# Optimization experiments

Measured on AMD Instinct MI355X. Metric: run time of the kernel, lower is better.

## Reference

```python
import jax, jax.numpy as jnp
from jax import lax

D_MODEL = 1024
BATCH = 8
SEQ = 2048
DEPTH = 1
DEC_BATCH = 128
DEC_SEQ = 4

A_HEAD = 64
A_HEADS = 8
A_WIDTH = A_HEADS * A_HEAD
A_RANK_W = 64
A_RANK_A = 64
A_RANK_G = 128
A_PROJ = 3 * A_WIDTH + A_RANK_W + A_RANK_A + A_RANK_G
A_LNX_EPS = 64e-5
B_HEADS = 4
B_HEAD = 128
B_WIDTH = B_HEADS * B_HEAD
CONV_K = 4
CONV_CH = 3 * B_WIDTH
B_PROJ = CONV_CH + 2 * B_HEADS + B_WIDTH
DELTA_CHUNK = 64
GATE_COLS = 2 * D_MODEL
IN_COLS = A_PROJ + B_PROJ + GATE_COLS
D_FF = 2816
RMS_EPS = 1e-6


F32 = jnp.float32


def _rms(x, w):
    x32 = x.astype(F32)
    y = x32 * lax.rsqrt(jnp.mean(x32 * x32, axis=-1, keepdims=True) + RMS_EPS) * w.astype(F32)
    return y.astype(x.dtype)


def _swiglu(x, wg, wu, wd):
    return (jax.nn.silu(x @ wg) * (x @ wu)) @ wd


def _l2norm(t):
    return t * lax.rsqrt(jnp.sum(t * t, axis=-1, keepdims=True) + 1e-6)


def _rwkv7(pa, s_shift, s_state, mu, w0, w2, a0, a2, g2, k_k, k_a, r_k, lnx_w, lnx_b):
    Bn, T, _ = pa.shape
    pa32 = pa.astype(F32)
    prev = jnp.concatenate([s_shift.astype(F32)[:, None], pa32[:, :-1]], axis=1)
    pm = pa32 + (prev - pa32) * mu.astype(F32)
    splits = (A_WIDTH, A_WIDTH + A_RANK_W, 2 * A_WIDTH + A_RANK_W,
              3 * A_WIDTH + A_RANK_W, 3 * A_WIDTH + A_RANK_W + A_RANK_A)
    r, wd, k, v, ad, gd = jnp.split(pm, splits, axis=-1)
    w_log = -jax.nn.softplus(-(w0.astype(F32) + jnp.tanh(wd) @ w2.astype(F32))) - 0.5
    decay = jnp.exp(-jnp.exp(w_log))
    a = jax.nn.sigmoid(a0.astype(F32) + ad @ a2.astype(F32))
    g = jax.nn.sigmoid(gd) @ g2.astype(F32)
    hs = lambda t: t.reshape(Bn, T, A_HEADS, A_HEAD)
    kk = hs(k * k_k.astype(F32))
    kk = kk / jnp.maximum(jnp.sqrt(jnp.sum(kk * kk, axis=-1, keepdims=True)), 1e-12)
    k = k * (1.0 + (a - 1.0) * k_a.astype(F32))
    r_h, k_h, v_h, a_h, d_h = hs(r), hs(k), hs(v), hs(a), hs(decay)

    def step(S, inp):
        r_t, d_t, k_t, v_t, kk_t, a_t = inp
        sa = jnp.einsum('bhvk,bhk->bhv', S, -kk_t)
        S = (S * d_t[:, :, None, :] + sa[..., None] * (kk_t * a_t)[:, :, None, :]
             + v_t[..., None] * k_t[:, :, None, :])
        return S, jnp.einsum('bhvk,bhk->bhv', S, r_t)

    xs = tuple(jnp.moveaxis(t, 1, 0) for t in (r_h, d_h, k_h, v_h, kk, a_h))
    S_fin, o = lax.scan(step, s_state.astype(F32), xs)
    o = jnp.moveaxis(o, 0, 1)
    mean = jnp.mean(o, axis=-1, keepdims=True)
    var = jnp.mean(jnp.square(o - mean), axis=-1, keepdims=True)
    o = ((o - mean) * lax.rsqrt(var + A_LNX_EPS)).reshape(Bn, T, A_WIDTH) * lnx_w.astype(F32) + lnx_b.astype(F32)
    bonus = jnp.sum(r_h * k_h * r_k.astype(F32), axis=-1, keepdims=True) * v_h
    o = (o + bonus.reshape(Bn, T, A_WIDTH)) * g
    return o, S_fin, pa32[:, -1]


def _chunked_gated_delta(q, k, v, beta, g, S0):
    Bn, T, H, DK = q.shape
    DV = v.shape[-1]
    C = min(DELTA_CHUNK, T)
    n = -(-T // C)
    pad = n * C - T

    def blk(t):
        t = jnp.pad(t, [(0, 0), (0, pad)] + [(0, 0)] * (t.ndim - 2))
        t = t.reshape((Bn, n, C) + t.shape[2:])
        return jnp.moveaxis(t, 3, 1)

    q, k, v, beta, g = blk(q), blk(k), blk(v), blk(beta), blk(g)
    gc = jnp.cumsum(g, axis=-1)
    idx = jnp.arange(C)
    incl = idx[:, None] >= idx[None, :]
    strict = idx[:, None] > idx[None, :]
    diff = gc[..., :, None] - gc[..., None, :]
    decay_mat = jnp.where(incl, jnp.exp(jnp.where(incl, diff, 0.0)), 0.0)
    kb = k * beta[..., None]
    A = jnp.where(strict, jnp.einsum('bhnik,bhnjk->bhnij', kb, k) * decay_mat, 0.0)
    M = A + jnp.eye(C, dtype=A.dtype)
    rhs = jnp.concatenate([v * beta[..., None], kb * jnp.exp(gc)[..., None]], axis=-1)
    sol = lax.linalg.triangular_solve(M, rhs, left_side=True, lower=True, unit_diagonal=True)
    u_c, w_c = sol[..., :DV], sol[..., DV:]
    qk = jnp.einsum('bhnik,bhnjk->bhnij', q, k) * decay_mat
    q_dec = q * jnp.exp(gc)[..., None]
    k_dec = k * jnp.exp(gc[..., -1:] - gc)[..., None]
    g_last = jnp.exp(gc[..., -1])

    def step(S, inp):
        u_t, w_t, qk_t, qd_t, kd_t, gl_t = inp
        v_new = u_t - jnp.einsum('bhck,bhkv->bhcv', w_t, S)
        o = jnp.einsum('bhck,bhkv->bhcv', qd_t, S) + jnp.einsum('bhij,bhjv->bhiv', qk_t, v_new)
        S = S * gl_t[..., None, None] + jnp.einsum('bhck,bhcv->bhkv', kd_t, v_new)
        return S, o

    xs = tuple(jnp.moveaxis(t, 2, 0) for t in (u_c, w_c, qk, q_dec, k_dec, g_last))
    S_fin, o = lax.scan(step, S0, xs)
    o = jnp.transpose(o, (1, 0, 3, 2, 4)).reshape(Bn, n * C, H, DV)[:, :T]
    return o, S_fin


def _gated_delta_branch(pb, s_conv, s_state, conv_w, A_log, dt_bias, norm_w):
    Bn, T, _ = pb.shape
    pb = pb.astype(F32)
    qkv = pb[..., :CONV_CH]
    a_in = pb[..., CONV_CH:CONV_CH + B_HEADS]
    b_in = pb[..., CONV_CH + B_HEADS:CONV_CH + 2 * B_HEADS]
    z = pb[..., CONV_CH + 2 * B_HEADS:]
    xp = jnp.concatenate([s_conv.astype(F32), qkv], axis=1)
    cw = conv_w.astype(F32)
    conv = sum(xp[:, i:i + T] * cw[i] for i in range(CONV_K))
    conv = jax.nn.silu(conv)
    new_conv = xp[:, T:]
    q, k, v = jnp.split(conv, 3, axis=-1)
    hs = lambda t: t.reshape(Bn, T, B_HEADS, B_HEAD)
    q = _l2norm(hs(q)) * (B_HEAD ** -0.5)
    k = _l2norm(hs(k))
    v = hs(v)
    beta = jax.nn.sigmoid(b_in)
    g = -jnp.exp(A_log.astype(F32)) * jax.nn.softplus(a_in + dt_bias.astype(F32))
    o, S_fin = _chunked_gated_delta(q, k, v, beta, g, s_state.astype(F32))
    o = o * lax.rsqrt(jnp.mean(o * o, axis=-1, keepdims=True) + RMS_EPS) * norm_w.astype(F32)
    o = o * jax.nn.silu(hs(z))
    return o.reshape(Bn, T, B_WIDTH), S_fin, new_conv


def _layer(x, s_rwkv, s_shift, s_delta, s_conv,
           ffn1_norm, ffn1_w_gate, ffn1_w_up, ffn1_w_down, mix_norm, w_in,
           rwkv_mu, rwkv_w0, rwkv_w2, rwkv_a0, rwkv_a2, rwkv_g2, rwkv_k_k, rwkv_k_a, rwkv_r_k,
           rwkv_lnx_w, rwkv_lnx_b, gdn_conv_w, gdn_A_log, gdn_dt_bias, gdn_norm_w,
           proj_a, proj_b, w_out, ffn2_norm, ffn2_w_gate, ffn2_w_up, ffn2_w_down):
    dt = x.dtype
    h = x + 0.5 * _swiglu(_rms(x, ffn1_norm), ffn1_w_gate, ffn1_w_up, ffn1_w_down)
    u = _rms(h, mix_norm)
    P = u @ w_in
    pa = P[..., :A_PROJ]
    pb = P[..., A_PROJ:A_PROJ + B_PROJ]
    gate_a = P[..., A_PROJ + B_PROJ:A_PROJ + B_PROJ + D_MODEL]
    gate_b = P[..., A_PROJ + B_PROJ + D_MODEL:]
    oa, rwkv_new, shift_new = _rwkv7(pa, s_shift, s_rwkv, rwkv_mu, rwkv_w0, rwkv_w2, rwkv_a0, rwkv_a2,
                                     rwkv_g2, rwkv_k_k, rwkv_k_a, rwkv_r_k, rwkv_lnx_w, rwkv_lnx_b)
    ob, delta_new, conv_new = _gated_delta_branch(pb, s_conv, s_delta, gdn_conv_w, gdn_A_log,
                                                  gdn_dt_bias, gdn_norm_w)
    merged = (jax.nn.sigmoid(gate_a) * (oa.astype(dt) @ proj_a)
              + jax.nn.sigmoid(gate_b) * (ob.astype(dt) @ proj_b))
    h = h + merged @ w_out
    h = h + 0.5 * _swiglu(_rms(h, ffn2_norm), ffn2_w_gate, ffn2_w_up, ffn2_w_down)
    return h, rwkv_new, shift_new, delta_new, conv_new


def setup_inputs(seed: int = 0) -> dict:
    key = jax.random.key(seed)
    ks = iter(jax.random.split(key, 48))
    L, D = DEPTH, D_MODEL

    def nrm(shape, scale):
        return jax.random.normal(next(ks), shape, F32) * scale

    inp = {}
    inp['x_prompt'] = nrm((BATCH, SEQ, D), 1.0)
    inp['x_sample'] = nrm((DEC_BATCH, DEC_SEQ, D), 1.0)
    inp['state_rwkv'] = nrm((L, DEC_BATCH, A_HEADS, A_HEAD, A_HEAD), 0.5)
    inp['state_rwkv_shift'] = nrm((L, DEC_BATCH, A_PROJ), 1.0)
    inp['state_delta'] = nrm((L, DEC_BATCH, B_HEADS, B_HEAD, B_HEAD), 0.1)
    inp['state_conv'] = nrm((L, DEC_BATCH, CONV_K - 1, CONV_CH), 1.0)
    inp['ffn1_norm'] = 1.0 + nrm((L, D), 0.05)
    inp['ffn1_w_gate'] = nrm((L, D, D_FF), D ** -0.5)
    inp['ffn1_w_up'] = nrm((L, D, D_FF), D ** -0.5)
    inp['ffn1_w_down'] = nrm((L, D_FF, D), D_FF ** -0.5)
    inp['mix_norm'] = 1.0 + nrm((L, D), 0.05)
    inp['w_in'] = nrm((L, D, IN_COLS), D ** -0.5)
    inp['rwkv_mu'] = jax.random.uniform(next(ks), (L, A_PROJ), F32)
    inp['rwkv_w0'] = -0.5 + nrm((L, A_WIDTH), 0.5)
    inp['rwkv_w2'] = nrm((L, A_RANK_W, A_WIDTH), A_RANK_W ** -0.5)
    inp['rwkv_a0'] = nrm((L, A_WIDTH), 0.1)
    inp['rwkv_a2'] = nrm((L, A_RANK_A, A_WIDTH), A_RANK_A ** -0.5)
    inp['rwkv_g2'] = nrm((L, A_RANK_G, A_WIDTH), A_RANK_G ** -0.5)
    inp['rwkv_k_k'] = 0.85 + nrm((L, A_WIDTH), 0.05)
    inp['rwkv_k_a'] = 1.0 + nrm((L, A_WIDTH), 0.05)
    inp['rwkv_r_k'] = nrm((L, A_HEADS, A_HEAD), 0.1)
    inp['rwkv_lnx_w'] = 1.0 + nrm((L, A_WIDTH), 0.05)
    inp['rwkv_lnx_b'] = nrm((L, A_WIDTH), 0.01)
    inp['gdn_conv_w'] = nrm((L, CONV_K, CONV_CH), CONV_K ** -0.5)
    inp['gdn_A_log'] = jnp.log(jax.random.uniform(next(ks), (L, B_HEADS), F32, 1.0, 16.0))
    inp['gdn_dt_bias'] = nrm((L, B_HEADS), 0.1)
    inp['gdn_norm_w'] = 1.0 + nrm((L, B_HEAD), 0.05)
    inp['proj_a'] = nrm((L, A_WIDTH, D), A_WIDTH ** -0.5)
    inp['proj_b'] = nrm((L, B_WIDTH, D), B_WIDTH ** -0.5)
    inp['w_out'] = nrm((L, D, D), D ** -0.5)
    inp['ffn2_norm'] = 1.0 + nrm((L, D), 0.05)
    inp['ffn2_w_gate'] = nrm((L, D, D_FF), D ** -0.5)
    inp['ffn2_w_up'] = nrm((L, D, D_FF), D ** -0.5)
    inp['ffn2_w_down'] = nrm((L, D_FF, D), D_FF ** -0.5)
    inp['final_norm'] = 1.0 + nrm((D,), 0.05)
    return inp


def reference(x_prompt, x_sample, state_rwkv, state_rwkv_shift, state_delta, state_conv,
              ffn1_norm, ffn1_w_gate, ffn1_w_up, ffn1_w_down, mix_norm, w_in,
              rwkv_mu, rwkv_w0, rwkv_w2, rwkv_a0, rwkv_a2, rwkv_g2, rwkv_k_k, rwkv_k_a, rwkv_r_k,
              rwkv_lnx_w, rwkv_lnx_b, gdn_conv_w, gdn_A_log, gdn_dt_bias, gdn_norm_w,
              proj_a, proj_b, w_out, ffn2_norm, ffn2_w_gate, ffn2_w_up, ffn2_w_down, final_norm):
# ... rest of the reference not shown
```

## Files before the change

### kernel.hip

```cpp
#include <hip/hip_runtime.h>
#include <cstdio>
#include <cstdint>

#ifndef MK_N_LAUNCHES
#define MK_N_LAUNCHES 1
#endif

#ifndef PROBE_SCAN2
#define PROBE_SCAN2 0
#endif
#ifndef PROBE_MODE
#define PROBE_MODE 0
#endif
#ifndef PROBE_LREP
#define PROBE_LREP -1
#endif
#ifndef PROBE_NX
#define PROBE_NX 4
#endif
#ifndef PROBE_REP
#define PROBE_REP -1
#endif
#define LAS __attribute__((address_space(3)))
#define GAS __attribute__((address_space(1)))
// ... 484 lines not shown
    {
        const int gt = F.bx * NTHREADS + F.tid, NGT = F.G * NTHREADS;
        h16* wab = (h16*)(ws + WS_WAB); h16* w2t = (h16*)(ws + WS_W2T); h16* a2t = (h16*)(ws + WS_A2T); h16* g2t = (h16*)(ws + WS_G2T);
        for (int i = gt; i < 16 * 1024; i += NGT) { const int j = i >> 10, k = i & 1023; const float v = (j < 8) ? a->in[11][(size_t)k * 5896 + PAQ_W + j] * a->in[10][k] : 0.f; wab[i] = __builtin_bit_cast(h16, (_Float16)v); }
        for (int i = gt; i < 512 * 64; i += NGT) { const int n = i >> 6, k = i & 63; w2t[i] = __builtin_bit_cast(h16, (_Float16)a->in[14][k * 512 + n]); a2t[i] = __builtin_bit_cast(h16, (_Float16)a->in[16][k * 512 + n]); }
        for (int i = gt; i < 512 * 128; i += NGT) { const int n = i >> 7, k = i & 127; g2t[i] = __builtin_bit_cast(h16, (_Float16)a->in[17][k * 512 + n]); }
    }
    h16* xh = (h16*)(ws + WS_A); float* ssq0 = (float*)(ws + WS_SSQ0);
    for (int m0 = gw; m0 < M; m0 += 4 * NGW) {
        f32x4 v[4][4];
#pragma unroll
        for (int r = 0; r < 4; ++r) { const int m = m0 + r * NGW; if (m < M) { const float* xrow = (m < MP) ? a->in[0] + (size_t)m * D : a->in[1] + (size_t)(m - MP) * D; const f32x4* xr = (const f32x4*)xrow + F.lane;
#pragma unroll
            for (int j = 0; j < 4; ++j) v[r][j] = xr[64 * j]; } }
#pragma unroll
        for (int r = 0; r < 4; ++r) { const int m = m0 + r * NGW; if (m < M) { u32x2* o8 = (u32x2*)(xh + (size_t)m * D) + F.lane; float s = 0.f;
#pragma unroll
            for (int j = 0; j < 4; ++j) { const f32x4 t = v[r][j]; s += (t.x * t.x + t.y * t.y) + (t.z * t.z + t.w * t.w); u32x2 w; w.x = pkh(t.x, t.y); w.y = pkh(t.z, t.w); o8[64 * j] = w; }
            s = wave_sum(s);
            if (F.lane == 0) ssq0[(size_t)m * 16] = s; } }
    }
}

__device__ __forceinline__ void ab_gemv(KArgs a, Frame& F) {
    const h16* hh = (const h16*)(a->ws + WS_A); const h16* wab = (const h16*)(a->ws + WS_WAB); float* ab = (float*)(a->ws + WS_AB);
    pg8::RowScale rs{(const float*)(a->ws + WS_SSQ1), 16};
    const int gw = F.bx * NWAVES + F.wave, NGW = F.G * NWAVES, n = F.lane & 15, q = F.lane >> 4;
    for (int tile = gw; tile < M / 16; tile += NGW) {
        const h16* ap = hh + (size_t)(tile * 16 + n) * D + 8 * q; const h16* bp = wab + (size_t)n * D + 8 * q;
        f32x4 acc0 = (f32x4){0.f, 0.f, 0.f, 0.f}, acc1 = acc0;
#pragma unroll 8
        for (int st = 0; st < 32; st += 2) {
            const f16x8 a0 = *(const f16x8*)(ap + 32 * st), b0 = *(const f16x8*)(bp + 32 * st), a1 = *(const f16x8*)(ap + 32 * st + 32), b1 = *(const f16x8*)(bp + 32 * st + 32);
            acc0 = __builtin_amdgcn_mfma_f32_16x16x32_f16(a0, b0, acc0, 0, 0, 0); acc1 = __builtin_amdgcn_mfma_f32_16x16x32_f16(a1, b1, acc1, 0, 0, 0);
        }
        if (n < 8) {
#pragma unroll
            for (int i = 0; i < 4; ++i) { const int row = tile * 16 + 4 * q + i; ab[(size_t)row * 8 + n] = (acc0[i] + acc1[i]) * rs(row); }
        }
    }
}

__device__ __forceinline__ void gdn_prep(KArgs a, Frame& F) {
    const h16* PAQ = (const h16*)(a->ws + WS_PAQ); h16* QK = (h16*)(a->ws + WS_A);
    const float* cwp = a->in[23];
    const int lane = F.lane, arr = lane >> 5, c4 = (lane & 31) * 4;
    const int gw = F.bx * NWAVES + F.wave, NGW = F.G * NWAVES;
    for (int item = gw; item < (M / 4) * 4; item += NGW) {
        const int hh = item & 3, run = item >> 2, row0 = 4 * run;
        const int qcol = (arr ? C_GK : C_Q) + hh * 128 + c4, qch = qcol - C_Q;
        f32x4 cwq[4];
#pragma unroll
        for (int i = 0; i < 4; ++i) cwq[i] = *(const f32x4*)(cwp + i * CONVCH + qch);
        const float qscale = arr ? 1.0f : 0.08838834764831845f;
        const h16* pq = PAQ + (size_t)row0 * PAQ_W + qcol;
        f32x4 w0, w1, w2;
        if (row0 >= MP) { const float* sc = a->in[5] + (size_t)((row0 - MP) >> 2) * 3 * CONVCH + qch; w0 = *(const f32x4*)sc; w1 = *(const f32x4*)(sc + CONVCH); w2 = *(const f32x4*)(sc + 2 * CONVCH); }
        else if ((row0 & (SEQ - 1)) == 0) { w0 = w1 = w2 = (f32x4){0.f, 0.f, 0.f, 0.f}; }
        else { w0 = unpk4(*(const u32x2*)(pq - 3 * PAQ_W)); w1 = unpk4(*(const u32x2*)(pq - 2 * PAQ_W)); w2 = unpk4(*(const u32x2*)(pq - PAQ_W)); }
        f32x4 xs[4];
#pragma unroll
        for (int i = 0; i < 4; ++i) xs[i] = unpk4(*(const u32x2*)(pq + (size_t)i * PAQ_W));
#pragma unroll
        for (int i = 0; i < 4; ++i) {
            f32x4 cv = w0 * cwq[0] + w1 * cwq[1] + w2 * cwq[2] + xs[i] * cwq[3];
            cv.x = fsilu(cv.x); cv.y = fsilu(cv.y); cv.z = fsilu(cv.z); cv.w = fsilu(cv.w);
            float ss = (cv.x * cv.x + cv.y * cv.y) + (cv.z * cv.z + cv.w * cv.w);
            ss = row_sum16(ss); ss += __shfl_xor(ss, 16);
            const float sc = __builtin_amdgcn_rsqf(ss + 1e-6f) * qscale;
            cv = cv * sc;
            u32x2 o; o.x = pkh(cv.x, cv.y); o.y = pkh(cv.z, cv.w);
            *(u32x2*)(QK + (size_t)(row0 + i) * D + arr * 512 + hh * 128 + c4) = o;
            w0 = w1; w1 = w2; w2 = xs[i];
        }
    }
    const int gt = F.bx * NTHREADS + F.tid, NGT = F.G * NTHREADS;
    for (int i = gt; i < NB_P * APROJ; i += NGT) { const int bb = i / APROJ, cc = i % APROJ; a->out[O_SHIFT_P + i] = h2f(PAQ[(size_t)(bb * SEQ + SEQ - 1) * PAQ_W + cc]); }
    for (int i = gt; i < NB_S * APROJ; i += NGT) { const int bb = i / APROJ, cc = i % APROJ; a->out[O_SHIFT_S + i] = h2f(PAQ[(size_t)(MP + bb * TS + TS - 1) * PAQ_W + cc]); }
    for (int i = gt; i < NB_P * 3 * CONVCH; i += NGT) { const int bb = i / (3 * CONVCH), r = (i / CONVCH) % 3, cc = i % CONVCH; a->out[O_CONV_P + i] = h2f(PAQ[(size_t)(bb * SEQ + SEQ - 3 + r) * PAQ_W + C_Q + cc]); }
    for (int i = gt; i < NB_S * 3 * CONVCH; i += NGT) { const int bb = i / (3 * CONVCH), r = (i / CONVCH) % 3, cc = i % CONVCH; a->out[O_CONV_S + i] = h2f(PAQ[(size_t)(MP + bb * TS + 1 + r) * PAQ_W + C_Q + cc]); }
}

constexpr int NBLK_P = SEQ / 16, NBLK = NBLK_P + 4;
constexpr int RX_BYTES = 8192, RY_BYTES = 12288, GY_BYTES = 10752;
constexpr int R_X = 0, R_Y = R_X + 2 * RX_BYTES, G_Y = 0;
static_assert(R_Y + 3 * RY_BYTES <= RING_BYTES && G_Y + 2 * GY_BYTES <= RING_BYTES, "scan LDS");

__device__ __forceinline__ int blk_row0(int j, int b, int sgrp) { return (j < NBLK_P) ? b * SEQ + 16 * j : MP + 16 * (4 * sgrp + (j - NBLK_P)); }
#define WG_BAR() do { asm volatile("s_waitcnt lgkmcnt(0)" ::: "memory"); __builtin_amdgcn_s_barrier(); asm volatile("" ::: "memory"); } while (0)

struct RwkvPre { u32x2 cr, cw, ck, ca, pr, pw, pk, pa; };
struct RwkvOps { u32x2 r, d, k, q, b; unsigned v; };
__device__ __forceinline__ RwkvOps rwkv_ld(const LAS unsigned char* Y, int s, int kq, int vi) {
    RwkvOps o; const LAS unsigned char* p = Y + s * 128 + kq * 8;
    o.r = *(const LAS u32x2*)(p); o.d = *(const LAS u32x2*)(p + 2048); o.k = *(const LAS u32x2*)(p + 4096); o.q = *(const LAS u32x2*)(p + 6144); o.b = *(const LAS u32x2*)(p + 8192);
    o.v = *(const LAS unsigned*)(Y + 10240 + s * 128 + vi * 4);
    return o;
}
__device__ __forceinline__ float rwkv_step(h2& S0, h2& S1, const RwkvOps& p) {
    float sa = __builtin_amdgcn_fdot2(S0, u2h(p.q.x), 0.f, false); sa = __builtin_amdgcn_fdot2(S1, u2h(p.q.y), sa, false);
    sa = -row_sum16(sa);
    const h2 sah = bc2(sa), vv = u2h(p.v);
    S0 = __builtin_elementwise_fma(S0, u2h(p.d.x), __builtin_elementwise_fma(vv, u2h(p.k.x), sah * u2h(p.b.x)));
    S1 = __builtin_elementwise_fma(S1, u2h(p.d.y), __builtin_elementwise_fma(vv, u2h(p.k.y), sah * u2h(p.b.y)));
    float o = __builtin_amdgcn_fdot2(S0, u2h(p.r.x), 0.f, false); o = __builtin_amdgcn_fdot2(S1, u2h(p.r.y), o, false);
    return row_sum16(o);
}

__device__ __forceinline__ void rwkv_role(KArgs a, Frame& F, int c, int mode) {
    const bool do_stage = (mode != 6), do_scan = (mode != 5), do_write = (mode < 3);
    const int w = F.wave, lane = F.lane;
    const int b = c >> 4, h = (c >> 1) & 7, half = c & 1;
    const h16* PAQ = (const h16*)(a->ws + WS_PAQ); h16* OB = (h16*)(a->ws + WS_PAQ) + C_Q; float* bon = (float*)(a->ws + WS_BON);
    const float* mu = a->in[12];
    LAS unsigned char* lds = F.lds;
    const int tsl = lane >> 4, kq = lane & 15;
    const int rwA = w & 3;
    const f32x4 mu_r = *(const f32x4*)(mu + C_R + h * 64 + 4 * kq), mu_w = *(const f32x4*)(mu + C_WD + 4 * kq), mu_k = *(const f32x4*)(mu + C_K + h * 64 + 4 * kq), mu_a = *(const f32x4*)(mu + C_AD + 4 * kq);
    const f32x4 kkw = *(const f32x4*)(a->in[18] + h * 64 + 4 * kq);
    const int o_r = C_R + h * 64 + 4 * kq, o_w = C_WD + 4 * kq, o_k = C_K + h * 64 + 4 * kq, o_a = C_AD + 4 * kq;
    const int sA = 4 * rwA + tsl;
    const int sVv = 2 * w + (lane >> 5), vloc = lane & 31, vcolp = C_V + h * 64 + 32 * half + vloc; const float mu_v = mu[vcolp];
    const int kb = 16 * rwA + kq;
    const float w0b = a->in[13][h * 64 + kb], a0b = a->in[15][h * 64 + kb], kab = a->in[19][h * 64 + kb], rkb = a->in[20][h * 64 + kb];
    f16x8 w2f[2], a2f[2];
    { const h16* w2t = (const h16*)(a->ws + WS_W2T) + (size_t)(h * 64 + kb) * 64 + 8 * tsl; const h16* a2t = (const h16*)(a->ws + WS_A2T) + (size_t)(h * 64 + kb) * 64 + 8 * tsl;
      w2f[0] = *(const f16x8*)w2t; w2f[1] = *(const f16x8*)(w2t + 32); a2f[0] = *(const f16x8*)a2t; a2f[1] = *(const f16x8*)(a2t + 32); }
    const int vi = 4 * w + tsl, vrow = 32 * half + vi;
    h2 S0 = (h2){0, 0}, S1 = (h2){0, 0};
    const int sgrp = b;

#define RW_PREFETCH(j) do { const int row_ = b * SEQ + 16 * (j) + sA; const h16* pc_ = PAQ + (size_t)row_ * PAQ_W; const h16* pp_ = pc_ - (((j) == 0 && sA == 0) ? 0 : PAQ_W); \
        pre.cr = *(const u32x2*)(pc_ + o_r); pre.cw = *(const u32x2*)(pc_ + o_w); pre.ck = *(const u32x2*)(pc_ + o_k); pre.ca = *(const u32x2*)(pc_ + o_a); \
        pre.pr = *(const u32x2*)(pp_ + o_r); pre.pw = *(const u32x2*)(pp_ + o_w); pre.pk = *(const u32x2*)(pp_ + o_k); pre.pa = *(const u32x2*)(pp_ + o_a); } while (0)
#define RW_STAGE_A(j, cr, cw, ck, ca, pr, pw, pk, pa) do { \
        LAS unsigned char* X_ = lds + R_X + ((j) & 1) * RX_BYTES; LAS unsigned char* Y_ = lds + R_Y + ((j) % 3) * RY_BYTES; \
        const f32x4 r_ = cr + (pr - cr) * mu_r, w_ = cw + (pw - cw) * mu_w, k_ = ck + (pk - ck) * mu_k, a_ = ca + (pa - ca) * mu_a; \
        { u32x2 t_; t_.x = pkh(r_.x, r_.y); t_.y = pkh(r_.z, r_.w); *(LAS u32x2*)(Y_ + 0 + sA * 128 + kq * 8) = t_; } \
        { u32x2 t_; t_.x = pkh(ftanh(w_.x), ftanh(w_.y)); t_.y = pkh(ftanh(w_.z), ftanh(w_.w)); *(LAS u32x2*)(X_ + 0 + sA * 128 + kq * 8) = t_; } \
        { u32x2 t_; t_.x = pkh(a_.x, a_.y); t_.y = pkh(a_.z, a_.w); *(LAS u32x2*)(X_ + 2048 + sA * 128 + kq * 8) = t_; } \
        *(LAS f32x4*)(X_ + 4096 + sA * 256 + kq * 16) = k_; \
        const f32x4 kkr_ = k_ * kkw; \
        float ss_ = (kkr_.x * kkr_.x + kkr_.y * kkr_.y) + (kkr_.z * kkr_.z + kkr_.w * kkr_.w); \
        ss_ = row_sum16(ss_); \
        const float inv_ = frcp(fmaxf(__builtin_amdgcn_sqrtf(ss_), 1e-12f)); \
        { const f32x4 kn_ = kkr_ * inv_; u32x2 t_; t_.x = pkh(kn_.x, kn_.y); t_.y = pkh(kn_.z, kn_.w); *(LAS u32x2*)(Y_ + 6144 + sA * 128 + kq * 8) = t_; } } while (0)
#define RW_STAGE_V(j, cv, pv) do { LAS unsigned char* Y_ = lds + R_Y + ((j) % 3) * RY_BYTES; \
        const float vl_ = (cv) + ((pv) - (cv)) * mu_v; *(LAS unsigned*)(Y_ + 10240 + sVv * 128 + vloc * 4) = pkh(vl_, vl_); } while (0)
#define RW_STAGE_B(j) do { \
        LAS unsigned char* X_ = lds + R_X + ((j) & 1) * RX_BYTES; LAS unsigned char* Y_ = lds + R_Y + ((j) % 3) * RY_BYTES; \
        f32x4 wacc_ = (f32x4){0.f, 0.f, 0.f, 0.f}, aacc_ = (f32x4){0.f, 0.f, 0.f, 0.f}; \
        _Pragma("unroll") for (int st_ = 0; st_ < 2; ++st_) { \
            const f16x8 ta_ = *(const LAS f16x8*)(X_ + 0 + kq * 128 + tsl * 16 + st_ * 64); \
            const f16x8 aa_ = *(const LAS f16x8*)(X_ + 2048 + kq * 128 + tsl * 16 + st_ * 64); \
            wacc_ = __builtin_amdgcn_mfma_f32_16x16x32_f16(ta_, w2f[st_], wacc_, 0, 0, 0); \
            aacc_ = __builtin_amdgcn_mfma_f32_16x16x32_f16(aa_, a2f[st_], aacc_, 0, 0, 0); } \
        const int row0_ = blk_row0((j), b, sgrp); \
        _Pragma("unroll") for (int i_ = 0; i_ < 4; ++i_) { \
            const int s_ = 4 * tsl + i_; \
            const float dd_ = fexp(-0.60653065971f * fsigmoid(w0b + wacc_[i_])); \
            const float av_ = fsigmoid(a0b + aacc_[i_]); \
            const float kr_ = *(const LAS float*)(X_ + 4096 + s_ * 256 + kb * 4); \
            const float kkv_ = h2f(*(const LAS h16*)(Y_ + 6144 + s_ * 128 + kb * 2)); \
            const float rv_ = h2f(*(const LAS h16*)(Y_ + 0 + s_ * 128 + kb * 2)); \
            const float kp_ = kr_ * (1.0f + (av_ - 1.0f) * kab); \
            *(LAS h16*)(Y_ + 2048 + s_ * 128 + kb * 2) = __builtin_bit_cast(h16, (_Float16)dd_); \
            *(LAS h16*)(Y_ + 4096 + s_ * 128 + kb * 2) = __builtin_bit_cast(h16, (_Float16)kp_); \
            *(LAS h16*)(Y_ + 8192 + s_ * 128 + kb * 2) = __builtin_bit_cast(h16, (_Float16)(kkv_ * av_)); \
            const float bp_ = row_sum16(rv_ * kp_ * rkb); \
            if (do_write && half == 0 && kq == 0) bon[(size_t)(row0_ + s_) * 32 + h * 4 + rwA] = bp_; } } while (0)

    RwkvPre pre; h16 pcv = 0, ppv = 0;
#define RW_PREFETCH_V(j) do { const int row_ = b * SEQ + 16 * (j) + sVv; pcv = PAQ[(size_t)row_ * PAQ_W + vcolp]; ppv = PAQ[(size_t)(row_ - (((j) == 0 && sVv == 0) ? 0 : 1)) * PAQ_W + vcolp]; } while (0)
    if (w < 4) RW_PREFETCH(0);
    RW_PREFETCH_V(0);
    for (int it = 0; it < NBLK_P + 2; ++it) {
        if (do_stage && it < NBLK_P) {
            if (w < 4) {
                const f32x4 cr = unpk4(pre.cr), cw = unpk4(pre.cw), ck = unpk4(pre.ck), ca = unpk4(pre.ca);
                f32x4 pr = unpk4(pre.pr), pw = unpk4(pre.pw), pk = unpk4(pre.pk), pa = unpk4(pre.pa);
                if (it == 0 && sA == 0) { pr = pw = pk = pa = (f32x4){0.f, 0.f, 0.f, 0.f}; }
                RW_STAGE_A(it, cr, cw, ck, ca, pr, pw, pk, pa);
                if (it + 1 < NBLK_P) RW_PREFETCH(it + 1);
            }
            { const float cv = h2f(pcv); float pv = h2f(ppv); if (it == 0 && sVv == 0) pv = 0.f; RW_STAGE_V(it, cv, pv); if (it + 1 < NBLK_P) RW_PREFETCH_V(it + 1); }
        }
        if (do_stage && w >= 4 && it >= 1 && it - 1 < NBLK_P) RW_STAGE_B(it - 1);
        if (do_scan && it >= 2) {
            const int j = it - 2;
            const LAS unsigned char* Y = lds + R_Y + (j % 3) * RY_BYTES;
            float osave = 0.f;
            RwkvOps cur = rwkv_ld(Y, 0, kq, vi);
#pragma unroll
            for (int s = 0; s < 16; ++s) {
                RwkvOps nxt = cur; if (s < 15) nxt = rwkv_ld(Y, s + 1, kq, vi);
                const float o = rwkv_step(S0, S1, cur);
                osave = (kq == s) ? o : osave; cur = nxt;
            }
            if (do_write) OB[(size_t)(b * SEQ + 16 * j + kq) * PAQ_W + h * 64 + vrow] = __builtin_bit_cast(h16, (_Float16)osave); else asm volatile("" :: "v"(osave));
        }
        WG_BAR();
    }
    if (!do_write) { asm volatile("" :: "v"(S0), "v"(S1)); return; }
    { float* sp = a->out + O_RWKV_P + ((size_t)(b * 8 + h)) * 4096 + vrow * 64 + 4 * kq; *(f32x4*)sp = (f32x4){(float)S0.x, (float)S0.y, (float)S1.x, (float)S1.y}; }
    for (int it = 0; it < 6; ++it) {
        if (it < 4) {
            const int j = NBLK_P + it, row0 = blk_row0(j, b, sgrp);
            if (w < 4) {
                const int row = row0 + sA; const h16* pc = PAQ + (size_t)row * PAQ_W;
                const f32x4 cr = unpk4(*(const u32x2*)(pc + o_r)), cw = unpk4(*(const u32x2*)(pc + o_w)), ck = unpk4(*(const u32x2*)(pc + o_k)), ca = unpk4(*(const u32x2*)(pc + o_a));
                f32x4 pr, pw, pk, pa;
                if ((sA & 3) == 0) {
                    const float* sp = a->in[3] + (size_t)((row - MP) >> 2) * APROJ;
                    pr = *(const f32x4*)(sp + o_r); pw = *(const f32x4*)(sp + o_w); pk = *(const f32x4*)(sp + o_k); pa = *(const f32x4*)(sp + o_a);
                } else {
                    const h16* pp = pc - PAQ_W;
                    pr = unpk4(*(const u32x2*)(pp + o_r)); pw = unpk4(*(const u32x2*)(pp + o_w)); pk = unpk4(*(const u32x2*)(pp + o_k)); pa = unpk4(*(const u32x2*)(pp + o_a));
                }
                RW_STAGE_A(j, cr, cw, ck, ca, pr, pw, pk, pa);
            }
            { const int row = row0 + sVv; const float cv = h2f(PAQ[(size_t)row * PAQ_W + vcolp]);
              const float pv = ((sVv & 3) == 0) ? a->in[3][(size_t)((row - MP) >> 2) * APROJ + vcolp] : h2f(PAQ[(size_t)(row - 1) * PAQ_W + vcolp]);
              RW_STAGE_V(j, cv, pv); }
        }
        if (w >= 4 && it >= 1 && it - 1 < 4) RW_STAGE_B(NBLK_P + it - 1);
        if (it >= 2) {
            const int j = NBLK_P + it - 2; const int row0 = blk_row0(j, b, sgrp);
            const LAS unsigned char* Y = lds + R_Y + (j % 3) * RY_BYTES;
            const size_t sbase = ((size_t)((row0 - MP) >> 2) * 8 + h) * 4096 + vrow * 64 + 4 * kq;
            f32x4 st[4];
#pragma unroll
            for (int q = 0; q < 4; ++q) st[q] = *(const f32x4*)(a->in[2] + sbase + (size_t)q * 8 * 4096);
            float osave = 0.f;
#pragma unroll
            for (int q = 0; q < 4; ++q) {
                S0 = (h2){(_Float16)st[q].x, (_Float16)st[q].y}; S1 = (h2){(_Float16)st[q].z, (_Float16)st[q].w};
#pragma unroll
                for (int s = 4 * q; s < 4 * q + 4; ++s) { const RwkvOps p = rwkv_ld(Y, s, kq, vi); const float o = rwkv_step(S0, S1, p); osave = (kq == s) ? o : osave; }
                *(f32x4*)(a->out + O_RWKV_S + sbase + (size_t)q * 8 * 4096) = (f32x4){(float)S0.x, (float)S0.y, (float)S1.x, (float)S1.y};
            }
            OB[(size_t)(row0 + kq) * PAQ_W + h * 64 + vrow] = __builtin_bit_cast(h16, (_Float16)osave);
        }
        WG_BAR();
    }
#undef RW_PREFETCH
#undef RW_PREFETCH_V
#undef RW_STAGE_A
#undef RW_STAGE_V
#undef RW_STAGE_B
}

struct GdnPre { u32x4 qk; h16 v[4]; float ain, bin, vb; };
struct GdnOps { u32x4 q, k; unsigned v; float eg, beta; unsigned meh; };
__device__ __forceinline__ GdnOps gdn_ld(const LAS unsigned char* Y, int s, int kq, int vi) {
    GdnOps o;
    o.q = *(const LAS u32x4*)(Y + 0 + s * 256 + kq * 16); o.k = *(const LAS u32x4*)(Y + 4096 + s * 256 + kq * 16);
    o.v = *(const LAS unsigned*)(Y + 8192 + s * 128 + vi * 4); o.eg = *(const LAS float*)(Y + 10240 + s * 16); o.beta = *(const LAS float*)(Y + 10240 + s * 16 + 4); o.meh = *(const LAS unsigned*)(Y + 10240 + s * 16 + 8);
    return o;
}
__device__ __forceinline__ float gdn_step(h2 (&S)[4], const GdnOps& p) {
    float ks = __builtin_amdgcn_fdot2(S[1], u2h(p.k.y), __builtin_amdgcn_fdot2(S[0], u2h(p.k.x), 0.f, false), false) + __builtin_amdgcn_fdot2(S[3], u2h(p.k.w), __builtin_amdgcn_fdot2(S[2], u2h(p.k.z), 0.f, false), false);
    ks = row_sum16(ks);
    const float vv = (float)u2h(p.v).x;
    const float dl = vv - p.eg * ks;
    const h2 dlh = bc2(dl), meh = u2h(p.meh);
    S[0] = __builtin_elementwise_fma(u2h(p.k.x), dlh, __builtin_elementwise_fma(S[0], meh, S[0])); S[1] = __builtin_elementwise_fma(u2h(p.k.y), dlh, __builtin_elementwise_fma(S[1], meh, S[1]));
    S[2] = __builtin_elementwise_fma(u2h(p.k.z), dlh, __builtin_elementwise_fma(S[2], meh, S[2])); S[3] = __builtin_elementwise_fma(u2h(p.k.w), dlh, __builtin_elementwise_fma(S[3], meh, S[3]));
    float o = __builtin_amdgcn_fdot2(S[0], u2h(p.q.x), 0.f, false); o = __builtin_amdgcn_fdot2(S[1], u2h(p.q.y), o, false);
    o = __builtin_amdgcn_fdot2(S[2], u2h(p.q.z), o, false); o = __builtin_amdgcn_fdot2(S[3], u2h(p.q.w), o, false);
    return row_sum16(o);
}

__device__ __forceinline__ void gdn_role(KArgs a, Frame& F, int cc, int mode) {
    const bool do_stage = (mode != 4), do_scan = (mode != 3), do_write = (mode < 3);
    const int w = F.wave, lane = F.lane;
    const int b = cc >> 4, hh = (cc >> 2) & 3, qt = cc & 3;
    const h16* PAQ = (const h16*)(a->ws + WS_PAQ); h16* OB = (h16*)(a->ws + WS_PAQ) + C_Q; const float* ab = (const float*)(a->ws + WS_AB);
    const float* cwp = a->in[23];
    LAS unsigned char* lds = F.lds;
    const h16* QK = (const h16*)(a->ws + WS_A);
    const int qarr = w >> 2, qslot = ((w & 3) << 2) + (lane >> 4), qj = lane & 15;
    const int qkoff = qarr * 512 + hh * 128 + 8 * qj;
    const int tsl = lane >> 4, kq = lane & 15;
    const int sV = 2 * w + (lane >> 5), vloc = lane & 31, vcolp = C_GV + hh * 128 + 32 * qt + vloc, vch = vcolp - C_Q;
    float cwv[4];
#pragma unroll
    for (int i = 0; i < 4; ++i) cwv[i] = cwp[i * CONVCH + vch];
// ... 482 lines not shown
```

Measured before the change: 1.486 ms.

## Replace per-token RWKV-7 prompt scan with chunked MFMA formulation and wave specialization

Replaces the sequential 16-step per-block RWKV-7 state recurrence for prompts with a chunked form. Cumulative log-decays are built with MFMA triangular sums, the intra-chunk interactions are resolved by a small triangular solve, and state updates and outputs are applied with MFMA matrix products. Waves take distinct pipeline roles: DMA and token-shift staging, decay and LoRA computation, the triangular solve, and the state/output update. Staging uses global_load_lds prefetch and the pipeline is deepened by one stage. This trades the serial dependency chain for more LDS traffic, fp16 rounding of decay-scaled terms, and extra pipeline complexity.

```diff
diff --git a/kernel.hip b/kernel.hip
--- a/kernel.hip
+++ b/kernel.hip
@@ -590,9 +590,10 @@
 }
 
 constexpr int NBLK_P = SEQ / 16, NBLK = NBLK_P + 4;
-constexpr int RX_BYTES = 8192, RY_BYTES = 12288, GY_BYTES = 10752;
-constexpr int R_X = 0, R_Y = R_X + 2 * RX_BYTES, G_Y = 0;
-static_assert(R_Y + 3 * RY_BYTES <= RING_BYTES && G_Y + 2 * GY_BYTES <= RING_BYTES, "scan LDS");
+constexpr int RX_BYTES = 8192, RY_BYTES = 17408, GY_BYTES = 10752;
+constexpr int ROPS_BYTES = 17664, RG_BYTES = 3584;
+constexpr int R_X = 0, R_Y = R_X + 2 * RX_BYTES, R_OPS = R_Y + 3 * RY_BYTES, R_G = R_OPS + 3 * ROPS_BYTES, G_Y = 0;
+static_assert(R_G + 2 * RG_BYTES <= RING_BYTES && G_Y + 2 * GY_BYTES <= RING_BYTES, "scan LDS");
 
 __device__ __forceinline__ int blk_row0(int j, int b, int sgrp) { return (j < NBLK_P) ? b * SEQ + 16 * j : MP + 16 * (4 * sgrp + (j - NBLK_P)); }
 #define WG_BAR() do { asm volatile("s_waitcnt lgkmcnt(0)" ::: "memory"); __builtin_amdgcn_s_barrier(); asm volatile("" ::: "memory"); } while (0)
@@ -617,6 +618,7 @@
 
 __device__ __forceinline__ void rwkv_role(KArgs a, Frame& F, int c, int mode) {
     const bool do_stage = (mode != 6), do_scan = (mode != 5), do_write = (mode < 3);
+    const bool do_c1 = (mode != 8), do_c2 = (mode != 8 && mode != 9), do_cons = (mode != 8 && mode != 9 && mode != 10);
     const int w = F.wave, lane = F.lane;
     const int b = c >> 4, h = (c >> 1) & 7, half = c & 1;
     const h16* PAQ = (const h16*)(a->ws + WS_PAQ); h16* OB = (h16*)(a->ws + WS_PAQ) + C_Q; float* bon = (float*)(a->ws + WS_BON);
@@ -654,7 +656,8 @@
         const float inv_ = frcp(fmaxf(__builtin_amdgcn_sqrtf(ss_), 1e-12f)); \
         { const f32x4 kn_ = kkr_ * inv_; u32x2 t_; t_.x = pkh(kn_.x, kn_.y); t_.y = pkh(kn_.z, kn_.w); *(LAS u32x2*)(Y_ + 6144 + sA * 128 + kq * 8) = t_; } } while (0)
 #define RW_STAGE_V(j, cv, pv) do { LAS unsigned char* Y_ = lds + R_Y + ((j) % 3) * RY_BYTES; \
-        const float vl_ = (cv) + ((pv) - (cv)) * mu_v; *(LAS unsigned*)(Y_ + 10240 + sVv * 128 + vloc * 4) = pkh(vl_, vl_); } while (0)
+        const float vl_ = (cv) + ((pv) - (cv)) * mu_v; *(LAS unsigned*)(Y_ + 10240 + sVv * 128 + vloc * 4) = pkh(vl_, vl_); \
+        *(LAS h16*)(Y_ + 16384 + vloc * 32 + sVv * 2) = __builtin_bit_cast(h16, (_Float16)vl_); } while (0)
 #define RW_STAGE_B(j) do { \
         LAS unsigned char* X_ = lds + R_X + ((j) & 1) * RX_BYTES; LAS unsigned char* Y_ = lds + R_Y + ((j) % 3) * RY_BYTES; \
         f32x4 wacc_ = (f32x4){0.f, 0.f, 0.f, 0.f}, aacc_ = (f32x4){0.f, 0.f, 0.f, 0.f}; \
@@ -666,7 +669,8 @@
         const int row0_ = blk_row0((j), b, sgrp); \
         _Pragma("unroll") for (int i_ = 0; i_ < 4; ++i_) { \
             const int s_ = 4 * tsl + i_; \
-            const float dd_ = fexp(-0.60653065971f * fsigmoid(w0b + wacc_[i_])); \
+            const float ld_ = -0.60653065971f * fsigmoid(w0b + wacc_[i_]); const float dd_ = fexp(ld_); \
+            *(LAS float*)(Y_ + 12288 + s_ * 256 + kb * 4) = ld_; \
             const float av_ = fsigmoid(a0b + aacc_[i_]); \
             const float kr_ = *(const LAS float*)(X_ + 4096 + s_ * 256 + kb * 4); \
             const float kkv_ = h2f(*(const LAS h16*)(Y_ + 6144 + s_ * 128 + kb * 2)); \
@@ -678,39 +682,215 @@
             const float bp_ = row_sum16(rv_ * kp_ * rkb); \
             if (do_write && half == 0 && kq == 0) bon[(size_t)(row0_ + s_) * 32 + h * 4 + rwA] = bp_; } } while (0)
 
-    RwkvPre pre; h16 pcv = 0, ppv = 0;
-#define RW_PREFETCH_V(j) do { const int row_ = b * SEQ + 16 * (j) + sVv; pcv = PAQ[(size_t)row_ * PAQ_W + vcolp]; ppv = PAQ[(size_t)(row_ - (((j) == 0 && sVv == 0) ? 0 : 1)) * PAQ_W + vcolp]; } while (0)
-    if (w < 4) RW_PREFETCH(0);
-    RW_PREFETCH_V(0);
-    for (int it = 0; it < NBLK_P + 2; ++it) {
-        if (do_stage && it < NBLK_P) {
-            if (w < 4) {
-                const f32x4 cr = unpk4(pre.cr), cw = unpk4(pre.cw), ck = unpk4(pre.ck), ca = unpk4(pre.ca);
-                f32x4 pr = unpk4(pre.pr), pw = unpk4(pre.pw), pk = unpk4(pre.pk), pa = unpk4(pre.pa);
-                if (it == 0 && sA == 0) { pr = pw = pk = pa = (f32x4){0.f, 0.f, 0.f, 0.f}; }
-                RW_STAGE_A(it, cr, cw, ck, ca, pr, pw, pk, pa);
-                if (it + 1 < NBLK_P) RW_PREFETCH(it + 1);
-            }
-            { const float cv = h2f(pcv); float pv = h2f(ppv); if (it == 0 && sVv == 0) pv = 0.f; RW_STAGE_V(it, cv, pv); if (it + 1 < NBLK_P) RW_PREFETCH_V(it + 1); }
+    {
+        constexpr int RAWR = 0, RAWW = 8192, RAWK = 16384, RAWA = 24576, RAWV = 32768, RAW_END = 36864;
+        constexpr int TWP = 144, CP = 136;
+        constexpr int AO0 = RAW_END, AO_TW = 0, AO_AD = 16 * TWP, AO_R = 32 * TWP, AO_KK = AO_R + 16 * CP, AO_KR = AO_KK + 16 * CP, AO_SLOT = ((AO_KR + 16 * CP + 63) / 64) * 64;
+        constexpr int VR0 = AO0 + 2 * AO_SLOT;
+        constexpr int TLP = 40;
+        constexpr int TL0 = VR0 + 4096, T_AR = 0, T_RR = 64 * TLP, T_BR = 2 * 64 * TLP, T_KR = 3 * 64 * TLP, T_BH = 4 * 64 * TLP, T_KH = 5 * 64 * TLP, T_PM = 6 * 64 * TLP, T_PC = T_PM + 256, TL_SLOT = T_PC + 256;
+        constexpr int TFP = 68;
+        constexpr int GG0 = TL0 + 3 * TL_SLOT, GG_TF = 0, GG_NK = 16 * TFP, GG_MB = GG_NK + 512, GG_MK = GG_MB + 512, GG_SLOT = ((GG_MK + 512 + 63) / 64) * 64, AM0 = GG0 + 2 * GG_SLOT, RC_END = AM0 + 1024;
+        static_assert(RC_END <= RING_BYTES, "rwkv chunk LDS");
+        const int n = kq, q = tsl;
+        const int wu = __builtin_amdgcn_readfirstlane(w);
+        constexpr int NIT = NBLK_P + 3;
+        if (wu < 4) {
+            float tri[4], mid[4];
+#pragma unroll
+            for (int s_ = 0; s_ < 4; ++s_) { tri[s_] = (4 * q + s_ <= n) ? 1.0f : 0.0f; mid[s_] = (4 * q + s_ <= 7) ? 1.0f : 0.0f; }
+            const int trp = (4 * q + (n >> 2)) * CP + (16 * wu + 4 * (n & 3)) * 2;
+            WG_BAR();
+            for (int it = 0; it < NIT; ++it) {
+                if (it >= 1 && it - 1 < NBLK_P) {
+                    const int jc = it - 1; const LAS unsigned char* AO = lds + AO0 + (jc & 1) * AO_SLOT; LAS unsigned char* P = lds + TL0 + (jc % 3) * TL_SLOT;
+                    f32x4 wacc = (f32x4){0.f, 0.f, 0.f, 0.f}, aacc = wacc;
+#pragma unroll
+                    for (int st = 0; st < 2; ++st) {
+                        const f16x8 ta = *(const LAS f16x8*)(AO + AO_TW + n * TWP + q * 16 + st * 64);
+                        const f16x8 aa = *(const LAS f16x8*)(AO + AO_AD + n * TWP + q * 16 + st * 64);
+                        wacc = __builtin_amdgcn_mfma_f32_16x16x32_f16(ta, w2f[st], wacc, 0, 0, 0);
+                        aacc = __builtin_amdgcn_mfma_f32_16x16x32_f16(aa, a2f[st], aacc, 0, 0, 0);
+                    }
+                    const f32x4 rv = unpk4(__builtin_bit_cast(u32x2, __builtin_amdgcn_ds_read_tr16_b64_v4i16((LAS v4i16_t*)(AO + AO_R + trp))));
+                    const f32x4 kkv = unpk4(__builtin_bit_cast(u32x2, __builtin_amdgcn_ds_read_tr16_b64_v4i16((LAS v4i16_t*)(AO + AO_KK + trp))));
+                    const f32x4 krv = unpk4(__builtin_bit_cast(u32x2, __builtin_amdgcn_ds_read_tr16_b64_v4i16((LAS v4i16_t*)(AO + AO_KR + trp))));
+                    f32x4 ld, av;
+#pragma unroll
+                    for (int e = 0; e < 4; ++e) { ld[e] = -0.60653065971f * fsigmoid(w0b + wacc[e]); av[e] = fsigmoid(a0b + aacc[e]); }
+                    f32x4 L = (f32x4){0.f, 0.f, 0.f, 0.f}, Lm = L, Lf = L;
+#pragma unroll
+                    for (int s_ = 0; s_ < 4; ++s_) {
+                        L = __builtin_amdgcn_mfma_f32_16x16x4f32(tri[s_], ld[s_], L, 0, 0, 0);
+                        Lm = __builtin_amdgcn_mfma_f32_16x16x4f32(mid[s_], ld[s_], Lm, 0, 0, 0);
+                        Lf = __builtin_amdgcn_mfma_f32_16x16x4f32(1.0f, ld[s_], Lf, 0, 0, 0);
+                    }
+                    const float lmid = Lm[0], PM = fexp(lmid), c15 = fexp(Lf[0] - lmid);
+                    f32x4 E, Em1, Ei;
+#pragma unroll
+                    for (int e = 0; e < 4; ++e) { E[e] = fexp(L[e] - lmid); Em1[e] = fexp(L[e] - ld[e] - lmid); Ei[e] = frcp(E[e]); }
+                    const f32x4 E15 = Ei * c15;
+                    const f32x4 kpv = krv * (1.0f + (av - 1.0f) * kab), kav = kkv * av;
+                    LAS unsigned char* tw = P + kb * TLP + q * 8;
+                    *(LAS f16x4*)(tw + T_AR) = cvt4(-kkv * Em1); *(LAS f16x4*)(tw + T_RR) = cvt4(rv * E);
+                    *(LAS f16x4*)(tw + T_BR) = cvt4(kav * Ei); *(LAS f16x4*)(tw + T_KR) = cvt4(kpv * Ei);
+                    *(LAS f16x4*)(tw + T_BH) = cvt4(kav * E15); *(LAS f16x4*)(tw + T_KH) = cvt4(kpv * E15);
+                    if (q == 0) { *(LAS float*)(P + T_PM + kb * 4) = PM; *(LAS float*)(P + T_PC + kb * 4) = PM * c15; }
+                    const int row0 = b * SEQ + 16 * jc;
+#pragma unroll
+                    for (int e = 0; e < 4; ++e) { const float bp = row_sum16(rv[e] * kpv[e] * rkb);
+                        if (do_write && half == 0 && n == 0) bon[(size_t)(row0 + 4 * q + e) * 32 + h * 4 + wu] = bp; }
+                }
+                WG_BAR();
+            }
+        } else if (wu < 6) {
+            const int wa = wu - 4;
+            const h16* gbase = PAQ + (size_t)(b * SEQ) * PAQ_W;
+            const unsigned gt0 = (unsigned)(((lane >> 3) * PAQ_W + (wa == 0 ? C_R + h * 64 : C_K + h * 64) + 8 * (lane & 7)) * 2);
+            const unsigned gt1 = (unsigned)(((lane >> 3) * PAQ_W + (wa == 0 ? C_WD : C_AD) + 8 * (lane & 7)) * 2);
+            const unsigned gtv = (unsigned)(((lane >> 2) * PAQ_W + C_V + h * 64 + 32 * half + 8 * (lane & 3)) * 2);
+            const int d0 = (wa == 0) ? RAWR : RAWK, d1 = (wa == 0) ? RAWW : RAWA;
+#define RC_DMA(j) do { const unsigned char* gb_ = (const unsigned char*)(gbase + (size_t)(16 * (j)) * PAQ_W); const int ro_ = ((16 * (j)) & 63) * 128; \
+                __builtin_amdgcn_global_load_lds((const unsigned*)(gb_ + gt0), (LAS unsigned*)(lds + d0 + ro_), 16, 0, 0); \
+                __builtin_amdgcn_global_load_lds((const unsigned*)(gb_ + gt0 + 8 * PAQ_W * 2), (LAS unsigned*)(lds + d0 + ro_ + 1024), 16, 0, 0); \
+                __builtin_amdgcn_global_load_lds((const unsigned*)(gb_ + gt1), (LAS unsigned*)(lds + d1 + ro_), 16, 0, 0); \
+                __builtin_amdgcn_global_load_lds((const unsigned*)(gb_ + gt1 + 8 * PAQ_W * 2), (LAS unsigned*)(lds + d1 + ro_ + 1024), 16, 0, 0); \
+                __builtin_amdgcn_global_load_lds((const unsigned*)(gb_ + gtv), (LAS unsigned*)(lds + RAWV + (ro_ >> 1)), 16, 0, 0); } while (0)
+            RC_DMA(0); RC_DMA(1);
+            asm volatile("s_waitcnt vmcnt(0)" ::: "memory");
+            const float mu_v0 = mu[C_V + h * 64 + 32 * half + 2 * kq], mu_v1 = mu[C_V + h * 64 + 32 * half + 2 * kq + 1];
+            WG_BAR();
+            for (int it = 0; it < NIT; ++it) {
+                if (it + 2 < NBLK_P) RC_DMA(it + 2);
+                if (it < NBLK_P) {
+                    LAS unsigned char* AO = lds + AO0 + (it & 1) * AO_SLOT;
+#pragma unroll
+                    for (int p = 0; p < 2; ++p) {
+                        const int i = 8 * wa + 4 * p + tsl, rowc = (16 * it + i) & 63, rowp = (rowc - 1) & 63;
+                        const f32x4 cr = unpk4(*(const LAS u32x2*)(lds + RAWR + rowc * 128 + kq * 8)), cw_ = unpk4(*(const LAS u32x2*)(lds + RAWW + rowc * 128 + kq * 8)),
+                                    ck = unpk4(*(const LAS u32x2*)(lds + RAWK + rowc * 128 + kq * 8)), ca = unpk4(*(const LAS u32x2*)(lds + RAWA + rowc * 128 + kq * 8));
+                        f32x4 pr = unpk4(*(const LAS u32x2*)(lds + RAWR + rowp * 128 + kq * 8)), pw = unpk4(*(const LAS u32x2*)(lds + RAWW + rowp * 128 + kq * 8)),
+                              pk = unpk4(*(const LAS u32x2*)(lds + RAWK + rowp * 128 + kq * 8)), pa = unpk4(*(const LAS u32x2*)(lds + RAWA + rowp * 128 + kq * 8));
+                        const unsigned cvu = *(const LAS unsigned*)(lds + RAWV + rowc * 64 + kq * 4); unsigned pvu = *(const LAS unsigned*)(lds + RAWV + rowp * 64 + kq * 4);
+                        if (it == 0 && i == 0) { pr = pw = pk = pa = (f32x4){0.f, 0.f, 0.f, 0.f}; pvu = 0u; }
+                        const f32x4 r_ = cr + (pr - cr) * mu_r, w_ = cw_ + (pw - cw_) * mu_w, k_ = ck + (pk - ck) * mu_k, a_ = ca + (pa - ca) * mu_a;
+                        { u32x2 t_; t_.x = pkh(r_.x, r_.y); t_.y = pkh(r_.z, r_.w); *(LAS u32x2*)(AO + AO_R + i * CP + kq * 8) = t_; }
+                        { u32x2 t_; t_.x = pkh(ftanh(w_.x), ftanh(w_.y)); t_.y = pkh(ftanh(w_.z), ftanh(w_.w)); *(LAS u32x2*)(AO + AO_TW + i * TWP + kq * 8) = t_; }
+                        { u32x2 t_; t_.x = pkh(a_.x, a_.y); t_.y = pkh(a_.z, a_.w); *(LAS u32x2*)(AO + AO_AD + i * TWP + kq * 8) = t_; }
+                        { u32x2 t_; t_.x = pkh(k_.x, k_.y); t_.y = pkh(k_.z, k_.w); *(LAS u32x2*)(AO + AO_KR + i * CP + kq * 8) = t_; }
+                        const f32x4 kkr = k_ * kkw;
+                        float ss = (kkr.x * kkr.x + kkr.y * kkr.y) + (kkr.z * kkr.z + kkr.w * kkr.w);
+                        ss = row_sum16(ss);
+                        const float inv = frcp(fmaxf(__builtin_amdgcn_sqrtf(ss), 1e-12f));
+                        { const f32x4 kn = kkr * inv; u32x2 t_; t_.x = pkh(kn.x, kn.y); t_.y = pkh(kn.z, kn.w); *(LAS u32x2*)(AO + AO_KK + i * CP + kq * 8) = t_; }
+                        { const h2 cv2 = u2h(cvu), pv2 = u2h(pvu); const float c0 = (float)cv2.x, c1 = (float)cv2.y;
+                          *(LAS unsigned*)(lds + VR0 + (it & 3) * 1024 + i * 64 + kq * 4) = pkh(c0 + ((float)pv2.x - c0) * mu_v0, c1 + ((float)pv2.y - c1) * mu_v1); }
+                    }
+                }
+                if (it + 2 < NBLK_P) asm volatile("s_waitcnt vmcnt(5)" ::: "memory"); else asm volatile("s_waitcnt vmcnt(0)" ::: "memory");
+                WG_BAR();
+            }
+#undef RC_DMA
+        } else if (wu == 6) {
+            const int tra = (4 * q + (n >> 2)) * TLP + (n & 3) * 8;
+            WG_BAR();
+            for (int it = 0; it < NIT; ++it) {
+                if (it >= 2 && it - 2 < NBLK_P) {
+                    const int jc = it - 2; const LAS unsigned char* P = lds + TL0 + (jc % 3) * TL_SLOT; LAS unsigned char* Gs = lds + GG0 + (jc & 1) * GG_SLOT; LAS unsigned char* AM = lds + AM0;
+                    f32x4 nb = (f32x4){0.f, 0.f, 0.f, 0.f}, nk = nb, mb = nb, mk = nb;
+#pragma unroll
+                    for (int s_ = 0; s_ < 4; ++s_) {
+                        const f16x4 ar = __builtin_bit_cast(f16x4, __builtin_amdgcn_ds_read_tr16_b64_v4i16((LAS v4i16_t*)(P + T_AR + 16 * s_ * TLP + tra)));
+                        const f16x4 rr = __builtin_bit_cast(f16x4, __builtin_amdgcn_ds_read_tr16_b64_v4i16((LAS v4i16_t*)(P + T_RR + 16 * s_ * TLP + tra)));
+                        const f16x4 br = __builtin_bit_cast(f16x4, __builtin_amdgcn_ds_read_tr16_b64_v4i16((LAS v4i16_t*)(P + T_BR + 16 * s_ * TLP + tra)));
+                        const f16x4 kr = __builtin_bit_cast(f16x4, __builtin_amdgcn_ds_read_tr16_b64_v4i16((LAS v4i16_t*)(P + T_KR + 16 * s_ * TLP + tra)));
+                        nb = MFMA16(ar, br, nb); nk = MFMA16(ar, kr, nk); mb = MFMA16(rr, br, mb); mk = MFMA16(rr, kr, mk);
+                    }
+#pragma unroll
+                    for (int r = 0; r < 4; ++r) { const int i = 4 * q + r;
+                        *(LAS float*)(AM + (i * 16 + n) * 4) = (i > n) ? nb[r] : 0.f;
+                        *(LAS h16*)(Gs + GG_NK + i * 32 + n * 2) = __builtin_bit_cast(h16, (_Float16)((i > n) ? nk[r] : 0.f));
+                        *(LAS h16*)(Gs + GG_MB + i * 32 + n * 2) = __builtin_bit_cast(h16, (_Float16)((i >= n) ? mb[r] : 0.f));
+                        *(LAS h16*)(Gs + GG_MK + i * 32 + n * 2) = __builtin_bit_cast(h16, (_Float16)((i >= n) ? mk[r] : 0.f)); }
+                    LDS_WAIT();
+                    float tc[16];
+#pragma unroll
+                    for (int r = 0; r < 16; ++r) {
+                        float arow[16];
+#pragma unroll
+                        for (int m4 = 0; 4 * m4 < r; ++m4) { const f32x4 av = *(const LAS f32x4*)(AM + (r * 16 + 4 * m4) * 4); arow[4 * m4] = av.x; arow[4 * m4 + 1] = av.y; arow[4 * m4 + 2] = av.z; arow[4 * m4 + 3] = av.w; }
+                        float a0 = (r == n) ? 1.0f : 0.0f, a1 = 0.f;
+#pragma unroll
+                        for (int m = 0; m + 1 < r; m += 2) { a0 += arow[m] * tc[m]; a1 += arow[m + 1] * tc[m + 1]; }
+                        if (r & 1) a0 += arow[r - 1] * tc[r - 1];
+                        tc[r] = a0 + a1;
+                    }
+                    if (q == 0) {
+#pragma unroll
+                        for (int r = 0; r < 16; ++r) *(LAS float*)(Gs + GG_TF + r * TFP + n * 4) = tc[r];
+                    }
+                }
+                WG_BAR();
+            }
+        } else {
+            f32x4 Xs[2][4];
+#pragma unroll
+            for (int cw = 0; cw < 2; ++cw)
+#pragma unroll
+                for (int t = 0; t < 4; ++t) Xs[cw][t] = (f32x4){0.f, 0.f, 0.f, 0.f};
+            const int tra = (4 * q + (n >> 2)) * TLP + (n & 3) * 8;
+            WG_BAR();
+            for (int it = 0; it < NIT; ++it) {
+                if (it >= 3) {
+                    const int jc = it - 3; const LAS unsigned char* P = lds + TL0 + (jc % 3) * TL_SLOT; const LAS unsigned char* Gs = lds + GG0 + (jc & 1) * GG_SLOT;
+                    const LAS unsigned char* VR = lds + VR0 + (jc & 3) * 1024;
+                    f16x4 art[4], rrt[4], bht[4], kht[4]; f32x4 pm4[4], pc4[4];
+#pragma unroll
+                    for (int t = 0; t < 4; ++t) {
+                        art[t] = __builtin_bit_cast(f16x4, __builtin_amdgcn_ds_read_tr16_b64_v4i16((LAS v4i16_t*)(P + T_AR + 16 * t * TLP + tra)));
+                        rrt[t] = __builtin_bit_cast(f16x4, __builtin_amdgcn_ds_read_tr16_b64_v4i16((LAS v4i16_t*)(P + T_RR + 16 * t * TLP + tra)));
+                        bht[t] = *(const LAS f16x4*)(P + T_BH + (16 * t + n) * TLP + q * 8); kht[t] = *(const LAS f16x4*)(P + T_KH + (16 * t + n) * TLP + q * 8);
+                        pm4[t] = *(const LAS f32x4*)(P + T_PM + (16 * t + 4 * q) * 4); pc4[t] = *(const LAS f32x4*)(P + T_PC + (16 * t + 4 * q) * 4);
+                    }
+                    const f16x4 nkf = *(const LAS f16x4*)(Gs + GG_NK + n * 32 + 8 * q), mbf = *(const LAS f16x4*)(Gs + GG_MB + n * 32 + 8 * q), mkf = *(const LAS f16x4*)(Gs + GG_MK + n * 32 + 8 * q);
+                    float tf[4];
+#pragma unroll
+                    for (int s_ = 0; s_ < 4; ++s_) tf[s_] = *(const LAS float*)(Gs + GG_TF + n * TFP + (4 * q + s_) * 4);
+#pragma unroll
+                    for (int cw = 0; cw < 2; ++cw) {
+                        const f16x4 Vf = __builtin_bit_cast(f16x4, __builtin_amdgcn_ds_read_tr16_b64_v4i16((LAS v4i16_t*)(VR + (4 * q + (n >> 2)) * 64 + (16 * cw + 4 * (n & 3)) * 2)));
+                        f16x4 Xp[4];
+#pragma unroll
+                        for (int t = 0; t < 4; ++t) Xp[t] = cvt4(Xs[cw][t] * pm4[t]);
+                        f32x4 Wa = (f32x4){0.f, 0.f, 0.f, 0.f}, Oa = Wa;
+#pragma unroll
+                        for (int t = 0; t < 4; ++t) { Wa = MFMA16(art[t], Xp[t], Wa); Oa = MFMA16(rrt[t], Xp[t], Oa); }
+                        Wa = MFMA16(nkf, Vf, Wa);
+                        f32x4 U = (f32x4){0.f, 0.f, 0.f, 0.f};
+#pragma unroll
+                        for (int s_ = 0; s_ < 4; ++s_) U = __builtin_amdgcn_mfma_f32_16x16x4f32(tf[s_], Wa[s_], U, 0, 0, 0);
+                        const f16x4 Ub = cvt4(U);
+                        Oa = MFMA16(mbf, Ub, Oa);
+                        Oa = MFMA16(mkf, Vf, Oa);
+#pragma unroll
+                        for (int t = 0; t < 4; ++t) Xs[cw][t] = MFMA16(bht[t], Ub, MFMA16(kht[t], Vf, Xs[cw][t] * pc4[t]));
+                        if (do_write) {
+#pragma unroll
+                            for (int r = 0; r < 4; ++r) OB[(size_t)(b * SEQ + 16 * jc + 4 * q + r) * PAQ_W + h * 64 + 32 * half + 16 * cw + n] = __builtin_bit_cast(h16, (_Float16)Oa[r]);
+                        }
+                    }
+                }
+                WG_BAR();
+            }
+            if (do_write) {
+#pragma unroll
+                for (int cw = 0; cw < 2; ++cw)
+#pragma unroll
+                    for (int t = 0; t < 4; ++t) *(f32x4*)(a->out + O_RWKV_P + ((size_t)(b * 8 + h)) * 4096 + (size_t)(32 * half + 16 * cw + n) * 64 + 16 * t + 4 * q) = Xs[cw][t];
+            }
         }
-        if (do_stage && w >= 4 && it >= 1 && it - 1 < NBLK_P) RW_STAGE_B(it - 1);
-        if (do_scan && it >= 2) {
-            const int j = it - 2;
-            const LAS unsigned char* Y = lds + R_Y + (j % 3) * RY_BYTES;
-            float osave = 0.f;
-            RwkvOps cur = rwkv_ld(Y, 0, kq, vi);
-#pragma unroll
-            for (int s = 0; s < 16; ++s) {
-                RwkvOps nxt = cur; if (s < 15) nxt = rwkv_ld(Y, s + 1, kq, vi);
-                const float o = rwkv_step(S0, S1, cur);
-                osave = (kq == s) ? o : osave; cur = nxt;
-            }
-            if (do_write) OB[(size_t)(b * SEQ + 16 * j + kq) * PAQ_W + h * 64 + vrow] = __builtin_bit_cast(h16, (_Float16)osave); else asm volatile("" :: "v"(osave));
-        }
-        WG_BAR();
-    }
-    if (!do_write) { asm volatile("" :: "v"(S0), "v"(S1)); return; }
-    { float* sp = a->out + O_RWKV_P + ((size_t)(b * 8 + h)) * 4096 + vrow * 64 + 4 * kq; *(f32x4*)sp = (f32x4){(float)S0.x, (float)S0.y, (float)S1.x, (float)S1.y}; }
+    }
+    if (!do_write) return;
     for (int it = 0; it < 6; ++it) {
         if (it < 4) {
             const int j = NBLK_P + it, row0 = blk_row0(j, b, sgrp);
```

Result: faster. 1.336 ms (-10.0%).
